# Kernel tuning notes

Hardware: AMD Instinct MI355X
Metric: run time of the kernel (lower is better)

## Reference

```python
import jax, jax.numpy as jnp
from jax import lax
import numpy as np

D_MODEL = 2048
BATCH = 8
SEQ = 2048
DEPTH = 4

GRID_W = 64
CTX_LEN = 256
EPS = 1e-6

CONV_W = 4
CONV_LEFT = 2

LRU_WIDTH = D_MODEL // 2
LRU_BLOCKS = 16
LRU_BLOCK = LRU_WIDTH // LRU_BLOCKS
LRU_C = 8.0

HEAD_DIM = 128
ATT_HEADS = D_MODEL // 256
ATT_KV_HEADS = 2
ATT_GROUP = ATT_HEADS // ATT_KV_HEADS
ATT_WIDTH = ATT_HEADS * HEAD_DIM
KV_WIDTH = ATT_KV_HEADS * HEAD_DIM
WINDOW = 128
ATT_BLOCK = 128
ROPE_THETA = 10000.0

SSD_WIDTH = D_MODEL // 2
SSD_HEAD_DIM = 64
SSD_HEADS = SSD_WIDTH // SSD_HEAD_DIM
SSD_GROUPS = 2
SSD_HPG = SSD_HEADS // SSD_GROUPS
SSD_STATE = 128
SSD_CHUNK = 128
SSD_BC = SSD_GROUPS * SSD_STATE
SSD_CONV_CH = SSD_WIDTH + 2 * SSD_BC

MIX_WIDTH = LRU_WIDTH + ATT_WIDTH + SSD_WIDTH
IN_SIZES = (LRU_WIDTH, LRU_WIDTH, ATT_WIDTH, KV_WIDTH, KV_WIDTH, ATT_WIDTH, SSD_CONV_CH, SSD_WIDTH, SSD_HEADS)
IN_WIDTH = sum(IN_SIZES)


def rmsnorm(x, w):
    xf = x.astype(jnp.float32)
    y = xf * lax.rsqrt(jnp.mean(xf * xf, axis=-1, keepdims=True) + EPS)
    return (y * w.astype(jnp.float32)).astype(x.dtype)


def modulation(cond, ada_w, ada_b):
    m = jax.nn.silu(cond) @ ada_w + ada_b
    return jnp.split(m, 3, axis=-1)


def split_cols(p):
    idx, acc = [], 0
    for s in IN_SIZES[:-1]:
        acc += s
        idx.append(acc)
    return jnp.split(p, idx, axis=-1)


def dwconv_centred(x, w, b):
    ch = x.shape[-1]
    y = lax.conv_general_dilated(x, w[:, None, :], window_strides=(1,),
                                 padding=[(CONV_LEFT, CONV_W - 1 - CONV_LEFT)],
                                 dimension_numbers=('NWC', 'WIO', 'NWC'),
                                 feature_group_count=ch)
    return y + b


def maybe_flip(t, rev):
    return jnp.flip(t, axis=1) if rev else t


def rope_2d(n_lat):
    rows = n_lat // GRID_W
    row = jnp.repeat(jnp.arange(rows), GRID_W).astype(jnp.float32)
    col = jnp.tile(jnp.arange(GRID_W), rows).astype(jnp.float32)
    n_freq = HEAD_DIM // 4
    inv = ROPE_THETA ** (-jnp.arange(n_freq, dtype=jnp.float32) / n_freq)
    ang = jnp.concatenate([row[:, None] * inv, col[:, None] * inv], axis=-1)
    return jnp.cos(ang), jnp.sin(ang)


def apply_rope(x, cos, sin):
    x1, x2 = jnp.split(x, 2, axis=-1)
    c = cos[None, :, None, :].astype(x.dtype)
    s = sin[None, :, None, :].astype(x.dtype)
    return jnp.concatenate([x1 * c - x2 * s, x1 * s + x2 * c], axis=-1)


def linear_scan(a, b, reverse):
    def combine(l, r):
        al, bl = l
        ar, br = r
        return al * ar, ar * bl + br
    _, h = lax.associative_scan(combine, (a, b), axis=1, reverse=reverse)
    return h


def rglru_scan(xc, w_a, b_a, w_x, b_x, lam, h0, reverse):
    bsz, L, W = xc.shape
    xf = xc.astype(jnp.float32)
    xb = xf.reshape(bsz, L, LRU_BLOCKS, LRU_BLOCK)
    r = jax.nn.sigmoid(jnp.einsum('blhi,hij->blhj', xb, w_a.astype(jnp.float32)).reshape(bsz, L, W) + b_a)
    i = jax.nn.sigmoid(jnp.einsum('blhi,hij->blhj', xb, w_x.astype(jnp.float32)).reshape(bsz, L, W) + b_x)
    log_a = -LRU_C * r * jax.nn.softplus(-lam.astype(jnp.float32))
    a = jnp.exp(log_a)
    b = jnp.sqrt(-jnp.expm1(2.0 * log_a)) * (i * xf)
    first = L - 1 if reverse else 0
    b = b.at[:, first].add(a[:, first] * h0)
    h = linear_scan(a, b, reverse)
    h_last = h[:, 0] if reverse else h[:, -1]
    return h, h_last


def rglru_mixer(xc, xl, conv_w, conv_b, ga_w, ga_b, gx_w, gx_b, lam):
    xc = dwconv_centred(xc, conv_w, conv_b)
    xl = dwconv_centred(xl, conv_w, conv_b)
    bsz = xl.shape[0]
    outs_c, outs_l = [], []
    for d, rev in enumerate((False, True)):
        h0 = jnp.zeros((bsz, LRU_WIDTH), jnp.float32)
        h_c, hc_last = rglru_scan(xc, ga_w[d], ga_b[d], gx_w[d], gx_b[d], lam[d], h0, rev)
        h_l, _ = rglru_scan(xl, ga_w[d], ga_b[d], gx_w[d], gx_b[d], lam[d], hc_last, rev)
        outs_c.append(h_c)
        outs_l.append(h_l)
    return (outs_c[0] + outs_c[1]).astype(xc.dtype), (outs_l[0] + outs_l[1]).astype(xl.dtype)


def window_attention(qc, kc, vc, ql, kl, vl, sink):
    bsz, S = ql.shape[:2]
    C = kc.shape[1]
    nb = S // ATT_BLOCK
    scale = HEAD_DIM ** -0.5
    sink_f = sink.astype(jnp.float32).reshape(ATT_KV_HEADS, ATT_GROUP)
    qb = ql.reshape(bsz, nb, ATT_BLOCK, ATT_KV_HEADS, ATT_GROUP, HEAD_DIM)
    pad = ((0, 0), (ATT_BLOCK, ATT_BLOCK), (0, 0), (0, 0))
    kp = jnp.pad(kl, pad).reshape(bsz, nb + 2, ATT_BLOCK, ATT_KV_HEADS, HEAD_DIM)
    vp = jnp.pad(vl, pad).reshape(bsz, nb + 2, ATT_BLOCK, ATT_KV_HEADS, HEAD_DIM)
    kb = jnp.concatenate([kp[:, :-2], kp[:, 1:-1], kp[:, 2:]], axis=2)
    vb = jnp.concatenate([vp[:, :-2], vp[:, 1:-1], vp[:, 2:]], axis=2)
    s_lat = jnp.einsum('bnqkgd,bnjkd->bnkgqj', qb, kb).astype(jnp.float32) * scale
    s_ctx = jnp.einsum('bnqkgd,bckd->bnkgqc', qb, kc).astype(jnp.float32) * scale
    qpos = jnp.arange(nb)[:, None] * ATT_BLOCK + jnp.arange(ATT_BLOCK)[None]
    kpos = jnp.arange(nb)[:, None] * ATT_BLOCK - ATT_BLOCK + jnp.arange(3 * ATT_BLOCK)[None]
    rel = qpos[:, :, None] - kpos[:, None, :]
    valid = (jnp.abs(rel) <= WINDOW) & (kpos[:, None, :] >= 0) & (kpos[:, None, :] < S)
    s_lat = jnp.where(valid[None, :, None, None], s_lat, -jnp.inf)
    sink_l = jnp.broadcast_to(sink_f[None, None, :, :, None, None], s_lat.shape[:-1] + (1,))
    p = jax.nn.softmax(jnp.concatenate([s_lat, s_ctx, sink_l], axis=-1), axis=-1)
    nk = 3 * ATT_BLOCK
    p_lat = p[..., :nk].astype(vl.dtype)
    p_ctx = p[..., nk:nk + C].astype(vl.dtype)
    o_l = jnp.einsum('bnkgqj,bnjkd->bnqkgd', p_lat, vb) + jnp.einsum('bnkgqc,bckd->bnqkgd', p_ctx, vc)
    o_l = o_l.reshape(bsz, S, ATT_WIDTH)
    qcg = qc.reshape(bsz, C, ATT_KV_HEADS, ATT_GROUP, HEAD_DIM)
    s_cc = jnp.einsum('bqkgd,bckd->bkgqc', qcg, kc).astype(jnp.float32) * scale
    sink_c = jnp.broadcast_to(sink_f[None, :, :, None, None], s_cc.shape[:-1] + (1,))
    pc = jax.nn.softmax(jnp.concatenate([s_cc, sink_c], axis=-1), axis=-1)[..., :C].astype(vc.dtype)
    o_c = jnp.einsum('bkgqc,bckd->bqkgd', pc, vc).reshape(bsz, C, ATT_WIDTH)
    return o_c, o_l


def ssd_chunked(x, dt, A, Bm, Cm, h0):
    bsz, L = x.shape[:2]
    Q = SSD_CHUNK
    nc = L // Q
    G, R = SSD_GROUPS, SSD_HPG
    x = x.astype(jnp.float32).reshape(bsz, nc, Q, G, R, SSD_HEAD_DIM)
    dt = dt.reshape(bsz, nc, Q, G, R)
    Bm = Bm.astype(jnp.float32).reshape(bsz, nc, Q, G, SSD_STATE)
    Cm = Cm.astype(jnp.float32).reshape(bsz, nc, Q, G, SSD_STATE)
    Acs = jnp.cumsum(dt * A.reshape(G, R), axis=2)
    A_last = Acs[:, :, -1]
    seg = Acs[:, :, :, None] - Acs[:, :, None, :]
    tril = jnp.tril(jnp.ones((Q, Q), bool))[:, :, None, None]
    decay = jnp.exp(jnp.where(tril, seg, -jnp.inf))
    CB = jnp.einsum('bcign,bcjgn->bcijg', Cm, Bm)
    Wm = CB[..., None] * decay * dt[:, :, None]
    y_diag = jnp.einsum('bcijgr,bcjgrp->bcigrp', Wm, x)
    w_state = jnp.exp(A_last[:, :, None] - Acs) * dt
    states = jnp.einsum('bcjgn,bcjgrp->bcgrpn', Bm, x * w_state[..., None])
    def step(h, inp):
        dec, st = inp
        return jnp.exp(dec)[..., None, None] * h + st, h
    h_final, h_in = lax.scan(step, h0, (jnp.moveaxis(A_last, 1, 0), jnp.moveaxis(states, 1, 0)))
    h_in = jnp.moveaxis(h_in, 0, 1)
    y_off = jnp.einsum('bcign,bcgrpn->bcigrp', Cm, h_in) * jnp.exp(Acs)[..., None]
    y = (y_diag + y_off).reshape(bsz, L, SSD_HEADS, SSD_HEAD_DIM)
    return y, h_final


def ssd_prep(xbc, conv_w, conv_b):
    xbc = jax.nn.silu(dwconv_centred(xbc, conv_w, conv_b))
    xs, Bm, Cm = jnp.split(xbc, [SSD_WIDTH, SSD_WIDTH + SSD_BC], axis=-1)
    bsz, L = xs.shape[:2]
    return (xs.reshape(bsz, L, SSD_HEADS, SSD_HEAD_DIM),
            Bm.reshape(bsz, L, SSD_GROUPS, SSD_STATE),
            Cm.reshape(bsz, L, SSD_GROUPS, SSD_STATE))


def ssd_mixer(xbc_c, z_c, dt_c, xbc_l, z_l, dt_l, conv_w, conv_b, dt_bias, A_log, D_skip, norm_w):
    xc, Bc, Cc = ssd_prep(xbc_c, conv_w, conv_b)
    xl, Bl, Cl = ssd_prep(xbc_l, conv_w, conv_b)
    bsz = xl.shape[0]
    Df = D_skip.astype(jnp.float32)[:, None]
    y_c = Df * xc.astype(jnp.float32)
    y_l = Df * xl.astype(jnp.float32)
    for d, rev in enumerate((False, True)):
        A = -jnp.exp(A_log[d].astype(jnp.float32))
        dtc = jax.nn.softplus(dt_c.astype(jnp.float32) + dt_bias[d])
        dtl = jax.nn.softplus(dt_l.astype(jnp.float32) + dt_bias[d])
        h0 = jnp.zeros((bsz, SSD_GROUPS, SSD_HPG, SSD_HEAD_DIM, SSD_STATE), jnp.float32)
        yc_d, hc = ssd_chunked(maybe_flip(xc, rev), maybe_flip(dtc, rev), A,
                               maybe_flip(Bc, rev), maybe_flip(Cc, rev), h0)
        yl_d, _ = ssd_chunked(maybe_flip(xl, rev), maybe_flip(dtl, rev), A,
                              maybe_flip(Bl, rev), maybe_flip(Cl, rev), hc)
        y_c = y_c + maybe_flip(yc_d, rev)
        y_l = y_l + maybe_flip(yl_d, rev)
    y_c = y_c.reshape(bsz, -1, SSD_WIDTH).astype(xbc_c.dtype)
    y_l = y_l.reshape(bsz, -1, SSD_WIDTH).astype(xbc_l.dtype)
    return rmsnorm(y_c * jax.nn.silu(z_c), norm_w), rmsnorm(y_l * jax.nn.silu(z_l), norm_w)

# ... rest of the reference not shown
```

## Files before the change

kernel.hip:

```cpp
#include <hip/hip_runtime.h>
#include <hip/hip_cooperative_groups.h>
#include <cstdio>
#include <cstdint>
namespace cg = cooperative_groups;
#define DUP_X1A 0
#define DUP_X1B 0
#define DUP_ATT 0
#define DUP_X3A 0
#define DUP_X3B 0
#define DUP_G1 0
#define DUP_P0 0
#define DUP_NORM 0
#define DUP_SYNC 0
#define DUP_E1 0
#define DUP_SWEEP1 0
#define DUP_G2 0
#define DUP_QK 0
#define E1SEL 0
#define DUP_SWEEP 0
#define DUP_STATES 0
#define DUP_FINAL 0
#define AMODE 0
#define FMODE 0
#define DUP_X1Q 0
// ... 500 lines not shown
            for (int q = 0; q < 16; ++q) { const int tl = seg * 16 + (D == 0 ? q : 15 - q); const float a = sA[tl * 64 + ch], bb = sB[tl * 64 + ch]; A = a * A; Bc = a * Bc + bb; }
            sSA[seg * 64 + ch] = A; sSB[seg * 64 + ch] = Bc;
        }
        lds_barrier();
        {
            float h = carry, cn = carry;
            const int myord = D == 0 ? seg : 7 - seg;
#pragma unroll
            for (int s = 0; s < 8; ++s) { const int sg = D == 0 ? s : 7 - s; const float a = sSA[sg * 64 + ch], bb = sSB[sg * 64 + ch]; cn = a * cn + bb; if (s < myord) h = cn; }
            carry = cn;
#pragma unroll
            for (int q = 0; q < 16; ++q) { const int tl = seg * 16 + (D == 0 ? q : 15 - q); h = sA[tl * 64 + ch] * h + sB[tl * 64 + ch]; sOut[tl * 72 + ch] = f2bf(h); }
        }
        lds_barrier();
#pragma unroll
        for (int k = 0; k < 2; ++k) {
            const int idx = tid + k * 512, rr = idx >> 3, ck = idx & 7;
            const u32x4 hv = *(const u32x4*)(sOut + rr * 72 + ck * 8);
            bf16_t* dst = SCR ? WS_P(p) + (tok0 + rr) * LDP + j * 64 + ck * 8 : WS_MIX(p) + (tok0 + rr) * MIXW + j * 64 + ck * 8;
            if (D == 0) *(u32x4*)dst = hv;
            else {
                const f32x8 a = unpack8(hv), f = unpack8(hfc[k]), g = unpack8(lgc[k]);
                f32x8 o;
#pragma unroll
                for (int e = 0; e < 8; ++e) o[e] = (a[e] + f[e]) * siluf(g[e]);
                *(u32x4*)dst = pack8(o);
            }
        }
    }
}

__device__ __forceinline__ void prep_elem(const Params& p, int l, int G) {
    const int gt = (int)blockIdx.x * 512 + tidx(), NT = G * 512;
    constexpr int NI = (NTOK / 4) * 192;
#pragma unroll 1
    for (int idx = gt; idx < NI; idx += NT) {
        const int tok = (idx / 192) * 4, cgi = idx % 192, b = tok / TPB, t = tok % TPB;
        const int lo = t < 256 ? 0 : 256, hi = t < 256 ? 256 : TPB;
        int col, CS, rs; const float *cw, *cb; bf16_t* dst; bool act;
        if (cgi < 128) { col = C_LX + cgi * 8; cw = p.lru_conv_w + l * 4096 + cgi * 8; CS = 1024; cb = p.lru_conv_b + l * 1024 + cgi * 8; act = false; dst = WS_LXC(p) + (size_t)tok * 1024 + cgi * 8; rs = 1024; }
        else { const int c2 = (cgi - 128) * 8; col = C_XBC + 1024 + c2; cw = p.ssd_conv_w + l * 6144 + 1024 + c2; CS = 1536; cb = p.ssd_conv_b + l * 1536 + 1024 + c2; act = true; dst = WS_SBC(p) + (size_t)tok * 512 + c2; rs = 512; }
        const bf16_t* src = WS_P(p) + (size_t)b * TPB * LDP + col;
        u32x4 raw[7];
#pragma unroll
        for (int r = 0; r < 7; ++r) { const int tt = t - 2 + r; raw[r] = (tt >= lo && tt < hi) ? *(const u32x4*)(src + (size_t)tt * LDP) : (u32x4){0u, 0u, 0u, 0u}; }
        const f32x4 b0 = *(const f32x4*)cb, b1 = *(const f32x4*)(cb + 4);
        f32x8 acc[4];
#pragma unroll
        for (int o = 0; o < 4; ++o) { acc[o][0] = b0.x; acc[o][1] = b0.y; acc[o][2] = b0.z; acc[o][3] = b0.w; acc[o][4] = b1.x; acc[o][5] = b1.y; acc[o][6] = b1.z; acc[o][7] = b1.w; }
#pragma unroll
        for (int k = 0; k < 4; ++k) {
            const f32x4 w0 = *(const f32x4*)(cw + k * CS), w1 = *(const f32x4*)(cw + k * CS + 4);
#pragma unroll
            for (int o = 0; o < 4; ++o) {
                const f32x8 v = unpack8(raw[o + k]);
                acc[o][0] += w0.x * v[0]; acc[o][1] += w0.y * v[1]; acc[o][2] += w0.z * v[2]; acc[o][3] += w0.w * v[3];
                acc[o][4] += w1.x * v[4]; acc[o][5] += w1.y * v[5]; acc[o][6] += w1.z * v[6]; acc[o][7] += w1.w * v[7];
            }
        }
#pragma unroll
        for (int o = 0; o < 4; ++o) {
            if (act) {
#pragma unroll
                for (int e = 0; e < 8; ++e) acc[o][e] = siluf(acc[o][e]);
            }
            *(u32x4*)(dst + (size_t)o * rs) = pack8(acc[o]);
        }
    }
}
struct PrepTile { int col0, ch0, t0, lo, hi, conv; const bf16_t* Pb; bf16_t* dst; };
__device__ __forceinline__ PrepTile prep_tile_decode(const Params& p, int item) {
    PrepTile T;
    const int t24 = item % 24, bc = item / 24, c = bc % NCH, b = bc / NCH;
    T.t0 = c * 128; T.Pb = WS_P(p) + (size_t)b * TPB * LDP; T.ch0 = 0; T.conv = t24 < 20;
    if (t24 < 16) { T.ch0 = t24 * 64; T.col0 = C_XBC + T.ch0; T.dst = WS_SXT(p) + ((size_t)((b * 18 + c) * 16 + t24)) * 8192; }
    else if (t24 < 20) { const int q = t24 - 16, g = q >> 1, nh = q & 1; T.ch0 = 1024 + g * 128 + nh * 64; T.col0 = C_XBC + T.ch0; T.dst = WS_SBT(p) + ((size_t)((b * 18 + c) * 2 + g)) * 16384 + (size_t)nh * 64 * 128; }
    else { const int q = t24 - 20, kh = q >> 1, dh = q & 1; T.col0 = C_V + kh * 128 + dh * 64; T.dst = WS_VT(p) + ((size_t)((b * 18 + c) * 2 + kh)) * 16384 + (size_t)dh * 64 * 128; }
    T.lo = T.t0 < 256 ? 0 : 256; T.hi = T.t0 < 256 ? 256 : TPB;
    return T;
}
__device__ __forceinline__ void prep_tile_load(const PrepTile& T, int tid, u32x4 (&raw)[2][4]) {
#pragma unroll
    for (int k = 0; k < 2; ++k) {
        const int idx = tid + k * 512, cgi = idx & 7, t = T.t0 + (idx >> 3);
#pragma unroll
        for (int q = 0; q < 4; ++q) {
            const int tt = T.conv ? t - 2 + q : t;
            const bool ok = T.conv ? (tt >= T.lo && tt < T.hi) : (q == 2);
            raw[k][q] = ok ? *(const u32x4*)(T.Pb + (size_t)tt * LDP + T.col0 + cgi * 8) : (u32x4){0u, 0u, 0u, 0u};
        }
    }
}
__device__ __forceinline__ void prep_tile_finish(const Params& p, int l, const PrepTile& T, int tid, const u32x4 (&raw)[2][4], unsigned char* shm) {
    bf16_t* sT = (bf16_t*)shm;
    const float* cw = p.ssd_conv_w + l * 6144 + T.ch0; const float* cb = p.ssd_conv_b + l * 1536 + T.ch0;
    lds_barrier();
#pragma unroll
    for (int k = 0; k < 2; ++k) {
        const int idx = tid + k * 512, cgi = idx & 7, tl = idx >> 3;
        f32x8 acc;
        if (T.conv) {
            const f32x4 b0 = *(const f32x4*)(cb + cgi * 8), b1 = *(const f32x4*)(cb + cgi * 8 + 4);
            acc[0] = b0.x; acc[1] = b0.y; acc[2] = b0.z; acc[3] = b0.w; acc[4] = b1.x; acc[5] = b1.y; acc[6] = b1.z; acc[7] = b1.w;
#pragma unroll
            for (int q = 0; q < 4; ++q) {
                const f32x8 v = unpack8(raw[k][q]);
                const f32x4 w0 = *(const f32x4*)(cw + q * 1536 + cgi * 8), w1 = *(const f32x4*)(cw + q * 1536 + cgi * 8 + 4);
                acc[0] += w0.x * v[0]; acc[1] += w0.y * v[1]; acc[2] += w0.z * v[2]; acc[3] += w0.w * v[3];
                acc[4] += w1.x * v[4]; acc[5] += w1.y * v[5]; acc[6] += w1.z * v[6]; acc[7] += w1.w * v[7];
            }
#pragma unroll
            for (int e = 0; e < 8; ++e) acc[e] = siluf(acc[e]);
        } else acc = unpack8(raw[k][2]);
#pragma unroll
        for (int e = 0; e < 8; ++e) sT[(cgi * 8 + e) * 130 + tl] = f2bf(acc[e]);
    }
    lds_barrier();
#pragma unroll
    for (int k = 0; k < 2; ++k) {
        const int idx = tid + k * 512, r = idx >> 4, ck = idx & 15;
        const unsigned* sp = (const unsigned*)(sT + r * 130 + ck * 8);
        u32x4 o; o.x = sp[0]; o.y = sp[1]; o.z = sp[2]; o.w = sp[3];
        *(u32x4*)(T.dst + r * 128 + ck * 8) = o;
    }
}
__device__ __forceinline__ void prep_tiles(const Params& p, int l, int bid, int G, unsigned char* shm) {
    const int tid = tidx();
    if (bid >= 3456) return;
    u32x4 raw[2][4], nraw[2][4];
    { const PrepTile T0 = prep_tile_decode(p, bid); prep_tile_load(T0, tid, raw); }
#pragma unroll 1
    for (int it = bid; it < 3456; it += G) {
        const bool more = it + G < 3456;
        if (more) { const PrepTile Tn = prep_tile_decode(p, it + G); prep_tile_load(Tn, tid, nraw); }
        { const PrepTile T = prep_tile_decode(p, it); prep_tile_finish(p, l, T, tid, raw, shm); }
        if (more) {
#pragma unroll
            for (int k = 0; k < 2; ++k)
#pragma unroll
                for (int q = 0; q < 4; ++q) raw[k][q] = nraw[k][q];
        }
    }
}
__device__ __forceinline__ void prep_dt_item(const Params& p, int l, int item) {
    const int tid = tidx();
    const int c = item % NCH, b = item / NCH;
    const int col32 = tid >> 4, h = col32 >> 1, d = col32 & 1, lane16 = tid & 15, seg = d == 0 ? lane16 : 15 - lane16;
    const float A = -__expf(p.ssd_A_log[(l * 2 + d) * 16 + h]), bias = p.ssd_dt_bias[(l * 2 + d) * 16 + h];
    const float* src = WS_DTP(p) + ((size_t)b * TPB + c * 128) * 16 + h;
    float dtv[8], cs[8], run = 0.f;
    float rawv[8];
#pragma unroll
    for (int q = 0; q < 8; ++q) { const int j = seg * 8 + (d == 0 ? q : 7 - q); rawv[q] = src[j * 16]; }
#pragma unroll
    for (int q = 0; q < 8; ++q) { dtv[q] = softplusf(rawv[q] + bias); run += dtv[q] * A; cs[q] = run; }
    float incl = run;
#pragma unroll
    for (int off = 1; off < 16; off <<= 1) { const float v = __shfl_up(incl, off, 16); if (lane16 >= off) incl += v; }
    const float excl = incl - run;
    float* dta = WS_DTA(p) + ((size_t)(b * 18 + c) * 128) * 32 + col32;
    float* acs = WS_ACS(p) + ((size_t)(b * 18 + c) * 128) * 32 + col32;
#pragma unroll
    for (int q = 0; q < 8; ++q) { const int j = seg * 8 + (d == 0 ? q : 7 - q); dta[j * 32] = dtv[q]; acs[j * 32] = cs[q] + excl; }
    if (lane16 == 15) WS_AL(p)[((b * 2 + d) * 18 + c) * 16 + h] = incl;
}
__device__ __forceinline__ void ssd_states_item(const Params& p, int l, int item, unsigned char* shm) {
    const int tid = tidx(), lane = tid & 63, wave = tid >> 6;
    const int g = item & 1, hh0 = ((item >> 1) & 1) * 4, bc = item >> 2, c = bc % NCH, b = bc / NCH;
    bf16_t* sBT = (bf16_t*)shm; bf16_t* sXw = (bf16_t*)(shm + 34816);
    float* sDt = (float*)(shm + 69632); float* sAcs = (float*)(shm + 77824); bf16_t* sO = (bf16_t*)(shm + 86016); float* sWg = (float*)(shm + 120832);
    const bf16_t* xt = WS_SXT(p) + ((size_t)((b * 18 + c) * 16 + g * 8)) * 8192;
    const bf16_t* btp = WS_SBT(p) + ((size_t)((b * 18 + c) * 2 + g)) * 16384;
    lds_barrier();
    {
        const size_t o = ((size_t)(b * 18 + c) * 128 + (tid >> 2)) * 32 + g * 16 + (tid & 3) * 4;
        const f32x4 vdt = *(const f32x4*)(WS_DTA(p) + o), vac = *(const f32x4*)(WS_ACS(p) + o);
        u32x4 bt[4];
#pragma unroll
        for (int k = 0; k < 4; ++k) { const int idx = tid + k * 512; bt[k] = *(const u32x4*)(btp + (idx >> 4) * 128 + (idx & 15) * 8); }
        *(f32x4*)(sDt + (tid >> 2) * 16 + (tid & 3) * 4) = vdt; *(f32x4*)(sAcs + (tid >> 2) * 16 + (tid & 3) * 4) = vac;
#pragma unroll
        for (int k = 0; k < 4; ++k) { const int idx = tid + k * 512; *(u32x4*)(sBT + (idx >> 4) * 136 + (idx & 15) * 8) = bt[k]; }
    }
    u32x4 xr[2];
#pragma unroll
    for (int k = 0; k < 2; ++k) { const int idx = tid + k * 512; xr[k] = *(const u32x4*)(xt + (size_t)hh0 * 8192 + (idx >> 4) * 128 + (idx & 15) * 8); }
    lds_barrier();
#pragma unroll
    for (int k = 0; k < 4; ++k) { const int idx = tid + k * 512, jj = idx >> 4, col = idx & 15; const float al = (col & 1) == 0 ? sAcs[127 * 16 + col] : sAcs[col]; sWg[col * 128 + jj] = __expf(al - sAcs[jj * 16 + col]) * sDt[jj * 16 + col]; }
#pragma unroll 1
    for (int hh = hh0; hh < hh0 + 4; ++hh) {
        const int h = g * 8 + hh;
        u32x4 xn[2] = {xr[0], xr[1]};
        if (hh < hh0 + 3) {
#pragma unroll
            for (int k = 0; k < 2; ++k) { const int idx = tid + k * 512; xn[k] = *(const u32x4*)(xt + (size_t)(hh + 1) * 8192 + (idx >> 4) * 128 + (idx & 15) * 8); }
        }
        lds_barrier();
#pragma unroll
        for (int k = 0; k < 2; ++k) {
            const int idx = tid + k * 512, pp = idx >> 4, j8 = (idx & 15) * 8;
            const f32x8 xv = unpack8(xr[k]);
#pragma unroll
            for (int d = 0; d < 2; ++d) {
                const f32x4 w0 = *(const f32x4*)(sWg + (hh * 2 + d) * 128 + j8), w1 = *(const f32x4*)(sWg + (hh * 2 + d) * 128 + j8 + 4);
                f32x8 o;
                o[0] = xv[0] * w0.x; o[1] = xv[1] * w0.y; o[2] = xv[2] * w0.z; o[3] = xv[3] * w0.w; o[4] = xv[4] * w1.x; o[5] = xv[5] * w1.y; o[6] = xv[6] * w1.z; o[7] = xv[7] * w1.w;
                *(u32x4*)(sXw + d * 8704 + pp * 136 + j8) = pack8(o);
            }
        }
        lds_barrier();
        const int mi = wave & 1, nj = wave >> 1;
#pragma unroll
        for (int d = 0; d < 2; ++d) {
            f32x16 acc;
#pragma unroll
            for (int r = 0; r < 16; ++r) acc[r] = 0.f;
            mm32<128>(acc, sXw + d * 8704 + mi * 32 * 136, 136, sBT + nj * 32 * 136, 136, lane);
#pragma unroll
            for (int r = 0; r < 16; ++r) sO[d * 8704 + (mi * 32 + rowmap32(r, lane)) * 136 + nj * 32 + (lane & 31)] = f2bf(acc[r]);
        }
        lds_barrier();
#pragma unroll
        for (int d = 0; d < 2; ++d) {
            bf16_t* base = WS_ST(p) + ((size_t)((b * 2 + d) * 18 + c) * 16 + h) * 8192;
#pragma unroll
            for (int k = 0; k < 2; ++k) { const int idx = tid + k * 512; *(u32x4*)(base + idx * 8) = *(const u32x4*)(sO + d * 8704 + (idx >> 4) * 136 + (idx & 15) * 8); }
        }
        xr[0] = xn[0]; xr[1] = xn[1];
    }
}
__device__ __forceinline__ void ssd_recur_item(const Params& p, int item) {
    const int tid = tidx();
    const int d = item & 1, h = (item >> 1) & 15, b = item >> 5;
    u32x4 s0[NCH], s1[NCH]; float ev[NCH];
#pragma unroll
    for (int pos = 0; pos < NCH; ++pos) {
        const int c = chunk_at(d, pos);
        const bf16_t* ptr = WS_ST(p) + ((size_t)((b * 2 + d) * 18 + c) * 16 + h) * 8192 + tid * 16;
        s0[pos] = *(const u32x4*)ptr; s1[pos] = *(const u32x4*)(ptr + 8);
        ev[pos] = WS_AL(p)[((b * 2 + d) * 18 + c) * 16 + h];
    }
    f32x8 h0, h1;
#pragma unroll
    for (int e = 0; e < 8; ++e) { h0[e] = 0.f; h1[e] = 0.f; }
#pragma unroll
    for (int pos = 0; pos < NCH; ++pos) {
        const int c = chunk_at(d, pos);
        bf16_t* ptr = WS_ST(p) + ((size_t)((b * 2 + d) * 18 + c) * 16 + h) * 8192 + tid * 16;
        *(u32x4*)ptr = pack8(h0); *(u32x4*)(ptr + 8) = pack8(h1);
        const float e = __expf(ev[pos]);
        h0 = h0 * e + unpack8(s0[pos]); h1 = h1 * e + unpack8(s1[pos]);
    }
}
template <int MODE>
__device__ __forceinline__ void ssd_final_item(const Params& p, int l, int item, unsigned char* shm) {
    const int tid = tidx(), lane = tid & 63, wave = tid >> 6;
    const int g = item & 1, hh0 = ((item >> 1) & 1) * 4, bc = item >> 2, c = bc % NCH, b = bc / NCH, t0 = c * 128;
    const size_t tok0 = (size_t)b * TPB + t0;
    bf16_t* sC = (bf16_t*)shm; bf16_t* sBW = (bf16_t*)(shm + 34816); bf16_t* sXT = (bf16_t*)(shm + 69632); bf16_t* sH = (bf16_t*)(shm + 87040);
    float* sDt = (float*)(shm + 104448); float* sAcs = (float*)(shm + 112640);
    bf16_t* sY = sBW;
    const bf16_t* xt = WS_SXT(p) + ((size_t)((b * 18 + c) * 16 + g * 8)) * 8192;
    const bf16_t* zt = WS_P(p) + tok0 * LDP + C_Z + g * 512;
    const bf16_t* hin0 = WS_ST(p) + ((size_t)((b * 2 + 0) * 18 + c) * 16 + g * 8) * 8192;
    const bf16_t* hin1 = WS_ST(p) + ((size_t)((b * 2 + 1) * 18 + c) * 16 + g * 8) * 8192;
    lds_barrier();
    u32x4 xr[2], zr[2], h0r[2];
    {
        const size_t o = ((size_t)(b * 18 + c) * 128 + (tid >> 2)) * 32 + g * 16 + (tid & 3) * 4;
        const f32x4 vdt = *(const f32x4*)(WS_DTA(p) + o), vac = *(const f32x4*)(WS_ACS(p) + o);
        u32x4 cr[4], br[4];
#pragma unroll
        for (int k = 0; k < 4; ++k) { const int idx = tid + k * 512; const bf16_t* s = WS_SBC(p) + (tok0 + (idx >> 4)) * 512 + g * 128 + (idx & 15) * 8; br[k] = *(const u32x4*)s; cr[k] = *(const u32x4*)(s + 256); }
#pragma unroll
        for (int k = 0; k < 2; ++k) {
            const int idx = tid + k * 512;
            xr[k] = *(const u32x4*)(xt + (size_t)hh0 * 8192 + (idx >> 4) * 128 + (idx & 15) * 8);
            zr[k] = *(const u32x4*)(zt + (size_t)(idx >> 3) * LDP + hh0 * 64 + (idx & 7) * 8);
            h0r[k] = *(const u32x4*)(hin0 + (size_t)hh0 * 8192 + idx * 8);
        }
        *(f32x4*)(sDt + (tid >> 2) * 16 + (tid & 3) * 4) = vdt; *(f32x4*)(sAcs + (tid >> 2) * 16 + (tid & 3) * 4) = vac;
#pragma unroll
        for (int k = 0; k < 4; ++k) { const int idx = tid + k * 512; *(u32x4*)(sC + (idx >> 4) * 136 + (idx & 15) * 8) = cr[k]; *(u32x4*)(sBW + (idx >> 4) * 136 + (idx & 15) * 8) = br[k]; }
    }
    lds_barrier();
    const int cmi = wave >> 1, cnj0 = (wave & 1) * 2;
    f32x16 cb0, cb1;
#pragma unroll
    for (int r = 0; r < 16; ++r) { cb0[r] = 0.f; cb1[r] = 0.f; }
    mm32<128>(cb0, sC + cmi * 32 * 136, 136, sBW + cnj0 * 32 * 136, 136, lane);
    mm32<128>(cb1, sC + cmi * 32 * 136, 136, sBW + (cnj0 + 1) * 32 * 136, 136, lane);
    const int ymi = wave & 3, ynj = wave >> 2;
#pragma unroll 1
    for (int hh = hh0; hh < hh0 + 4; ++hh) {
        const int h = g * 8 + hh;
        lds_barrier();
#pragma unroll
        for (int k = 0; k < 2; ++k) { const int idx = tid + k * 512; *(u32x4*)(sXT + (idx >> 4) * 136 + (idx & 15) * 8) = xr[k]; *(u32x4*)(sH + (idx >> 4) * 136 + (idx & 15) * 8) = h0r[k]; }
        u32x4 h1r[2];
#pragma unroll
        for (int k = 0; k < 2; ++k) h1r[k] = *(const u32x4*)(hin1 + (size_t)hh * 8192 + (tid + k * 512) * 8);
        f32x16 yacc;
#pragma unroll
        for (int r = 0; r < 16; ++r) yacc[r] = 0.f;
#pragma unroll 1
        for (int d = 0; d < 2; ++d) {
            const int col = hh * 2 + d;
            if (d == 1) {
                lds_barrier();
#pragma unroll
                for (int k = 0; k < 2; ++k) { const int idx = tid + k * 512; *(u32x4*)(sH + (idx >> 4) * 136 + (idx & 15) * 8) = h1r[k]; }
            }
            if (MODE < 2) {
                float aci[16];
#pragma unroll
                for (int r = 0; r < 16; ++r) aci[r] = sAcs[(cmi * 32 + rowmap32(r, lane)) * 16 + col];
#pragma unroll
                for (int tt = 0; tt < 2; ++tt) {
                    const int jg = (cnj0 + tt) * 32 + (lane & 31);
                    const float acj = sAcs[jg * 16 + col], dtj = sDt[jg * 16 + col];
                    const int dj0 = jg - cmi * 32 - 4 * (lane >> 5), dj = d == 0 ? dj0 : -dj0;
#pragma unroll
                    for (int r = 0; r < 16; ++r) {
                        const int ro = (r & 3) + 8 * (r >> 2);
                        const int sd = d == 0 ? dj - ro : dj + ro;
                        float arg = aci[r] - acj; arg = sd <= 0 ? arg : -INFINITY;
                        const float cbv = tt == 0 ? cb0[r] : cb1[r];
                        sBW[(cmi * 32 + rowmap32(r, lane)) * 136 + jg] = f2bf(cbv * __expf(arg) * dtj);
                    }
                }
            }
            lds_barrier();
            f32x16 ad, ao;
#pragma unroll
            for (int r = 0; r < 16; ++r) { ad[r] = 0.f; ao[r] = 0.f; }
            if (MODE < 3) { mm32<128>(ad, sBW + ymi * 32 * 136, 136, sXT + ynj * 32 * 136, 136, lane);
            mm32<128>(ao, sC + ymi * 32 * 136, 136, sH + ynj * 32 * 136, 136, lane); }
#pragma unroll
            for (int r = 0; r < 16; ++r) { const int ig = ymi * 32 + rowmap32(r, lane); yacc[r] += ad[r] + __expf(sAcs[ig * 16 + col]) * ao[r]; }
            if (d == 0 && hh < hh0 + 3) {
#pragma unroll
                for (int k = 0; k < 2; ++k) {
                    const int idx = tid + k * 512;
                    xr[k] = *(const u32x4*)(xt + (size_t)(hh + 1) * 8192 + (idx >> 4) * 128 + (idx & 15) * 8);
                    h0r[k] = *(const u32x4*)(hin0 + (size_t)(hh + 1) * 8192 + idx * 8);
                }
            }
        }
        const float Dh = p.ssd_D[l * 16 + h];
        const int pl = ynj * 32 + (lane & 31);
#pragma unroll
        for (int r = 0; r < 16; ++r) { const int ig = ymi * 32 + rowmap32(r, lane); yacc[r] += Dh * bf2f(sXT[pl * 136 + ig]); }
        lds_barrier();
#pragma unroll
        for (int r = 0; r < 16; ++r) { const int ig = ymi * 32 + rowmap32(r, lane); sY[ig * 72 + pl] = f2bf(yacc[r]); }
        lds_barrier();
#pragma unroll
        for (int k = 0; k < 2; ++k) {
            const int idx = tid + k * 512, rr = idx >> 3, pk = idx & 7;
            const f32x8 yv = unpack8(*(const u32x4*)(sY + rr * 72 + pk * 8)), zv = unpack8(zr[k]);
            f32x8 o;
#pragma unroll
            for (int e = 0; e < 8; ++e) o[e] = yv[e] * siluf(zv[e]);
            if (MODE < 1) *(u32x4*)(WS_MIX(p) + (tok0 + rr) * MIXW + 2048 + h * 64 + pk * 8) = pack8(o); else asm volatile("" :: "v"(o[0]), "v"(o[7]));
        }
        if (hh < hh0 + 3) {
#pragma unroll
            for (int k = 0; k < 2; ++k) { const int idx = tid + k * 512; zr[k] = *(const u32x4*)(zt + (size_t)(idx >> 3) * LDP + (hh + 1) * 64 + (idx & 7) * 8); }
        }
    }
}
__device__ __forceinline__ void ssd_norm_phase(const Params& p, int l, int G) {
    const int lane = tidx() & 63, wave = tidx() >> 6;
    for (int row = blockIdx.x * 8 + wave; row < NTOK; row += G * 8) {
        bf16_t* rp = WS_MIX(p) + (size_t)row * MIXW + 2048;
        f32x8 v0 = unpack8(*(const u32x4*)(rp + lane * 8)), v1 = unpack8(*(const u32x4*)(rp + 512 + lane * 8));
        float ss = 0.f;
#pragma unroll
        for (int e = 0; e < 8; ++e) ss += v0[e] * v0[e] + v1[e] * v1[e];
        ss = wave_sum(ss);
        const float rstd = rsqrtf(ss * (1.f / 1024.f) + 1e-6f);
        const float* nw = p.ssd_norm_w + l * 1024;
#pragma unroll
        for (int e = 0; e < 8; ++e) { v0[e] = v0[e] * rstd * nw[lane * 8 + e]; v1[e] = v1[e] * rstd * nw[512 + lane * 8 + e]; }
        *(u32x4*)(rp + lane * 8) = pack8(v0); *(u32x4*)(rp + 512 + lane * 8) = pack8(v1);
    }
}

template <int MODE>
__device__ __forceinline__ void attn_item(const Params& p, int l, int item, unsigned char* shm) {
    const int tid = tidx(), lane = tid & 63, wave = tid >> 6, fr = lane & 15, fq = lane >> 4;
    const int hp = item & 3, bq = item >> 2, qblk = bq % NCH, b = bq / NCH, kh = hp >> 1;
    const bf16_t* P = WS_P(p);
    bf16_t* sK = (bf16_t*)shm; bf16_t* sVT = (bf16_t*)(shm + 34816); bf16_t* sPw = (bf16_t*)(shm + 69632) + wave * (2 * 16 * 136);
    const size_t tokq0 = (size_t)b * TPB + qblk * 128;
    bf16x8 aq[2][4];
#pragma unroll
    for (int hd = 0; hd < 2; ++hd)
#pragma unroll
        for (int kk = 0; kk < 4; ++kk) aq[hd][kk] = *(const bf16x8*)(P + (tokq0 + wave * 16 + fr) * LDP + C_Q + (hp * 2 + hd) * 128 + kk * 32 + 8 * fq);
    float m[2][4], ls[2][4]; f32x4 O[2][8];
#pragma unroll
    for (int hd = 0; hd < 2; ++hd) {
        const float sink = p.att_sink[l * 8 + hp * 2 + hd];
#pragma unroll
        for (int r = 0; r < 4; ++r) { m[hd][r] = sink; ls[hd][r] = 1.f; }
#pragma unroll
        for (int nd = 0; nd < 8; ++nd) O[hd][nd] = (f32x4){0.f, 0.f, 0.f, 0.f};
    }
    const int nlat = qblk - 2;
    const int kb_lo = nlat - 1 < 0 ? 0 : nlat - 1, kb_hi = nlat + 1 > 15 ? 15 : nlat + 1;
    const int ntl = qblk < 2 ? 2 : 2 + (kb_hi - kb_lo + 1);
    u32x4 kr[4], vr[4];
    const bf16_t* vtb = WS_VT(p) + ((size_t)(b * 18) * 2 + kh) * 16384;
    {
        const bf16_t* kbase = P + ((size_t)b * TPB) * LDP + C_K + kh * 128;
#pragma unroll
        for (int k = 0; k < 4; ++k) { const int idx = tid + k * 512; kr[k] = *(const u32x4*)(kbase + (size_t)(idx >> 4) * LDP + (idx & 15) * 8); vr[k] = *(const u32x4*)(vtb + idx * 8); }
    }
#pragma unroll 1
    for (int ti = 0; ti < ntl; ++ti) {
        const bool masked = ti >= 2; const int kb = kb_lo + (ti - 2);
        lds_barrier();
#pragma unroll
        for (int k = 0; k < 4; ++k) {
            const int idx = tid + k * 512;
            *(u32x4*)(sK + (idx >> 4) * 136 + (idx & 15) * 8) = kr[k];
            *(u32x4*)(sVT + (idx >> 4) * 136 + (idx & 15) * 8) = vr[k];
        }
        if (ti + 1 < ntl) {
            const int tn = ti + 1, t0n = tn < 2 ? tn * 128 : 256 + (kb_lo + (tn - 2)) * 128;
            const bf16_t* kbase = P + ((size_t)b * TPB + t0n) * LDP + C_K + kh * 128;
            const bf16_t* vtn = vtb + (size_t)(t0n >> 7) * 32768;
#pragma unroll
            for (int k = 0; k < 4; ++k) { const int idx = tid + k * 512; kr[k] = *(const u32x4*)(kbase + (size_t)(idx >> 4) * LDP + (idx & 15) * 8); vr[k] = *(const u32x4*)(vtn + idx * 8); }
        }
        lds_barrier();
#pragma unroll 1
        for (int hf = 0; hf < 2; ++hf) {
            f32x4 s[2][4];
#pragma unroll
            for (int nt = 0; nt < 4; ++nt) {
                s[0][nt] = (f32x4){0.f, 0.f, 0.f, 0.f}; s[1][nt] = (f32x4){0.f, 0.f, 0.f, 0.f};
#pragma unroll
                for (int kk = 0; kk < 4; ++kk) {
                    const bf16x8 bk = *(const bf16x8*)(sK + ((hf * 4 + nt) * 16 + fr) * 136 + kk * 32 + 8 * fq);
                    s[0][nt] = __builtin_amdgcn_mfma_f32_16x16x32_bf16(aq[0][kk], bk, s[0][nt], 0, 0, 0);
                    s[1][nt] = __builtin_amdgcn_mfma_f32_16x16x32_bf16(aq[1][kk], bk, s[1][nt], 0, 0, 0);
                }
                __builtin_amdgcn_sched_barrier(0);
            }
            if (masked) {
#pragma unroll
                for (int nt = 0; nt < 4; ++nt)
#pragma unroll
                    for (int r = 0; r < 4; ++r) { const int rel = (nlat * 128 + wave * 16 + fq * 4 + r) - (kb * 128 + (hf * 4 + nt) * 16 + fr); if (rel > 128 || rel < -128) { s[0][nt][r] = -INFINITY; s[1][nt][r] = -INFINITY; } }
            }
#pragma unroll
            for (int hd = 0; hd < 2; ++hd) {
                float alpha[4];
#pragma unroll
                for (int r = 0; r < 4; ++r) {
                    float mx = fmaxf(fmaxf(s[hd][0][r], s[hd][1][r]), fmaxf(s[hd][2][r], s[hd][3][r]));
                    mx = row16_max(mx);
                    const float mn = fmaxf(m[hd][r], mx);
                    alpha[r] = __expf(m[hd][r] - mn); m[hd][r] = mn;
                    float rs = 0.f;
#pragma unroll
                    for (int nt = 0; nt < 4; ++nt) { const float pv = __expf(s[hd][nt][r] - mn); s[hd][nt][r] = pv; rs += pv; }
                    rs = row16_sum(rs);
                    ls[hd][r] = ls[hd][r] * alpha[r] + rs;
                }
#pragma unroll
                for (int nd = 0; nd < 8; ++nd) { O[hd][nd].x *= alpha[0]; O[hd][nd].y *= alpha[1]; O[hd][nd].z *= alpha[2]; O[hd][nd].w *= alpha[3]; }
#pragma unroll
                for (int nt = 0; nt < 4; ++nt)
#pragma unroll
                    for (int r = 0; r < 4; ++r) sPw[hd * (16 * 136) + (fq * 4 + r) * 136 + nt * 16 + fr] = f2bf(s[hd][nt][r]);
            }
            asm volatile("s_waitcnt lgkmcnt(0)" ::: "memory");
#pragma unroll
            for (int kk = 0; kk < 2; ++kk) {
                const bf16x8 ap0 = *(const bf16x8*)(sPw + fr * 136 + kk * 32 + 8 * fq);
                const bf16x8 ap1 = *(const bf16x8*)(sPw + 16 * 136 + fr * 136 + kk * 32 + 8 * fq);
#pragma unroll
                for (int nd = 0; nd < 8; ++nd) {
                    const bf16x8 bv = *(const bf16x8*)(sVT + (nd * 16 + fr) * 136 + hf * 64 + kk * 32 + 8 * fq);
                    O[0][nd] = __builtin_amdgcn_mfma_f32_16x16x32_bf16(ap0, bv, O[0][nd], 0, 0, 0);
                    O[1][nd] = __builtin_amdgcn_mfma_f32_16x16x32_bf16(ap1, bv, O[1][nd], 0, 0, 0);
                    if (nd == 3) __builtin_amdgcn_sched_barrier(0);
                }
                __builtin_amdgcn_sched_barrier(0);
            }
            asm volatile("s_waitcnt lgkmcnt(0)" ::: "memory");
        }
    }
#pragma unroll
    for (int hd = 0; hd < 2; ++hd) {
        const int hq = hp * 2 + hd;
        u32x4 agr[4];
#pragma unroll
        for (int k = 0; k < 4; ++k) { const int idx = tid + k * 512; agr[k] = *(const u32x4*)(P + (tokq0 + (idx >> 4)) * LDP + C_AG + hq * 128 + (idx & 15) * 8); }
        lds_barrier();
#pragma unroll
        for (int r = 0; r < 4; ++r) {
            const float il = __builtin_amdgcn_rcpf(ls[hd][r]);
#pragma unroll
            for (int nd = 0; nd < 8; ++nd) sK[(wave * 16 + fq * 4 + r) * 136 + nd * 16 + fr] = f2bf(O[hd][nd][r] * il);
        }
        lds_barrier();
#pragma unroll
        for (int k = 0; k < 4; ++k) {
            const int idx = tid + k * 512, rr = idx >> 4, ck = idx & 15;
            const f32x8 ov = unpack8(*(const u32x4*)(sK + rr * 136 + ck * 8)), gv = unpack8(agr[k]);
            f32x8 o;
#pragma unroll
            for (int e = 0; e < 8; ++e) o[e] = ov[e] * siluf(gv[e]);
            *(u32x4*)(WS_MIX(p) + (tokq0 + rr) * MIXW + 1024 + hq * 128 + ck * 8) = pack8(o);
        }
    }
}

#define XB_TMO      128
#define XB_XCNT(j)  (256  + 64 * (j))
#define XB_XSUB(j)  (1280 + 64 * (j))
#define XB_XGEN(j)  (2304 + 64 * (j))
#define XB_TOP      3328
#define XB_TOPGEN   3392
#define XCD_BAR_WORDS 3456
#define XB_SPIN_CAP (1u << 18)
#define LAS __attribute__((address_space(3)))
__device__ __forceinline__ unsigned xb_ld(unsigned* p)              { return __hip_atomic_load(p, __ATOMIC_RELAXED, __HIP_MEMORY_SCOPE_AGENT); }
__device__ __forceinline__ unsigned xb_add(unsigned* p, unsigned v) { return __hip_atomic_fetch_add(p, v, __ATOMIC_RELAXED, __HIP_MEMORY_SCOPE_AGENT); }
__device__ __forceinline__ unsigned xb_xcc_id() { return (unsigned)__builtin_amdgcn_s_getreg((3 << 11) | 20) & 0xFu; }
#define XB_SPIN(cond, bar) do { unsigned _sp = 0; while (cond) { __builtin_amdgcn_s_sleep(1); \
    if ((++_sp & 255u) == 0u) { if (xb_ld(&(bar)[XB_TMO])) break; if (_sp > XB_SPIN_CAP) { atomicAdd(&(bar)[XB_TMO], 1u); break; } } } } while (0)
struct XcdBarrier { unsigned* bar; unsigned x; volatile LAS unsigned* st; };
__device__ __forceinline__ XcdBarrier xcd_barrier_post(unsigned* bar, volatile LAS unsigned* st) {
    XcdBarrier b; b.bar = bar; b.x = xb_xcc_id(); b.st = st;
    if (tidx() == 0) (void)xb_add(&bar[XB_XCNT(b.x)], 1u);
    return b;
}
__device__ __forceinline__ void xcd_barrier_complete(unsigned* bar, unsigned x, unsigned& nloc, unsigned& nx) {
    const unsigned G = gridDim.x * gridDim.y * gridDim.z;
    unsigned sum, cnt, mine, sp = 0u;
    for (;;) {
        sum = 0u; cnt = 0u; mine = 0u;
#pragma unroll
        for (unsigned j = 0; j < 16; ++j) { const unsigned c = xb_ld(&bar[XB_XCNT(j)]); sum += c; cnt += (c > 0u) ? 1u : 0u; mine = (j == x) ? c : mine; }
        if (sum == G) break;
        __builtin_amdgcn_s_sleep(1);
        if ((++sp & 255u) == 0u) { if (xb_ld(&bar[XB_TMO])) break; if (sp > XB_SPIN_CAP) { atomicAdd(&bar[XB_TMO], 1u); break; } }
    }
    nloc = mine > 0u ? mine : 1u; nx = cnt > 0u ? cnt : 1u;
}
__device__ __forceinline__ void xcd_barrier(const XcdBarrier& b) {
    asm volatile("s_waitcnt vmcnt(0)" ::: "memory");
    __syncthreads();
    if (tidx() == 0) {
        unsigned* bar = b.bar;
        __builtin_amdgcn_s_waitcnt(0);
        unsigned nloc = b.st[0], nx = b.st[1];
        if (nloc == 0u) { xcd_barrier_complete(bar, b.x, nloc, nx); b.st[0] = nloc; b.st[1] = nx; }
        const unsigned old = xb_add(&bar[XB_XSUB(b.x)], 1u);
        const unsigned gen = old / nloc;
        if (old + 1u == (gen + 1u) * nloc) {
            __builtin_amdgcn_fence(__ATOMIC_RELEASE, "agent");
            asm volatile("s_waitcnt vmcnt(0)" ::: "memory");
            const unsigned og = xb_add(&bar[XB_TOP], 1u);
            const unsigned tg = og / nx;
            if (og + 1u == (tg + 1u) * nx) xb_add(&bar[XB_TOPGEN], 1u);
            else XB_SPIN(xb_ld(&bar[XB_TOPGEN]) == tg, bar);
            __builtin_amdgcn_fence(__ATOMIC_ACQUIRE, "agent");
            xb_add(&bar[XB_XGEN(b.x)], 1u);
            asm volatile("s_waitcnt vmcnt(0)" ::: "memory");
        } else {
            XB_SPIN(xb_ld(&bar[XB_XGEN(b.x)]) == gen, bar);
            __builtin_amdgcn_fence(__ATOMIC_ACQUIRE, "agent");
            asm volatile("s_waitcnt vmcnt(0)" ::: "memory");
        }
    }
    __syncthreads();
}


#define QUEUE_LOOP(ctr, NITEMS, BODY) do { \
    volatile LAS unsigned* _mb = (volatile LAS unsigned*)(shm + LDS_CTL + 8); \
    int it = bid; \
    while (it < (NITEMS)) { \
        unsigned _nx = 0u; if (tidx() == 0) _nx = xb_add((ctr), 1u) + (unsigned)G; \
        BODY; \
        __syncthreads(); \
        if (tidx() == 0) _mb[0] = _nx; \
        __syncthreads(); \
        it = (int)_mb[0]; \
    } } while (0)

__global__ __launch_bounds__(512) void mega(Params p) {
    extern __shared__ __attribute__((aligned(16))) unsigned char shm[];
    cg::grid_group grid = cg::this_grid();
    const int G = (int)gridDim.x, bid = (int)blockIdx.x;
    if (tidx() < 4) ((volatile LAS unsigned*)(shm + LDS_CTL))[tidx()] = 0u;
    __syncthreads();
    unsigned* qctr = (unsigned*)(p.ws + OFF_BAR) + 3584;
    const XcdBarrier xb = xcd_barrier_post((unsigned*)(p.ws + OFF_BAR), (volatile LAS unsigned*)(shm + LDS_CTL));
    for (int rep = 0; rep < 1 + DUP_P0; ++rep) phase0(p, shm, G);
    grid.sync();
#pragma unroll 1
    for (int l = 0; l < 4; ++l) {
        for (int rep = 0; rep < 1 + DUP_NORM; ++rep) norm_phase(p, l, G);
        xcd_barrier(xb);
        {
            pg8::Gemm g{WS_U(p), WS_WTIN(p) + (size_t)l * 7424 * 2048, NTOK, 7168, 2048};
            pg8::Order S; S.init(72, 28, G, bid, 0);
            EpiG1 E{WS_P(p)};
            for (int rep = 0; rep < 1 + DUP_G1; ++rep) pg8::gemm_phase<EpiG1, pg8::Order>((PG8_LAS unsigned char*)shm, g, S, E);
            {
                const int tq = tidx(), wave = tq >> 6, lane = tq & 63, fr = lane & 15, fq = lane >> 4;
                for (int wu = bid * 8 + wave; wu < NTOK / 16; wu += G * 8) {
                    const bf16_t* ap = WS_U(p) + (size_t)(wu * 16 + fr) * 2048 + 8 * fq;
                    const bf16_t* bp = WS_WTIN(p) + ((size_t)l * 7424 + 7168 + fr) * 2048 + 8 * fq;
                    f32x4 acc = (f32x4){0.f, 0.f, 0.f, 0.f};
#pragma unroll 8
                    for (int kk = 0; kk < 64; ++kk) { const bf16x8 a = *(const bf16x8*)(ap + kk * 32), bq = *(const bf16x8*)(bp + kk * 32); acc = __builtin_amdgcn_mfma_f32_16x16x32_bf16(a, bq, acc, 0, 0, 0); }
#pragma unroll
                    for (int r = 0; r < 4; ++r) WS_DTP(p)[(size_t)(wu * 16 + fq * 4 + r) * 16 + fr] = acc[r];
                }
            }
        }
        for (int rep = 0; rep < 1 + DUP_SYNC; ++rep) xcd_barrier(xb);
        for (int rep = 0; rep < 1 + DUP_E1; ++rep) {
            if (rep == 0 || E1SEL == 0 || E1SEL == 1) for (int it = bid; it < 144; it += G) prep_dt_item(p, l, it);
            if (rep == 0 || E1SEL == 0 || E1SEL == 2) { __syncthreads(); prep_tiles(p, l, bid, G, shm); }
            if (rep == 0 || E1SEL == 0 || E1SEL == 3) prep_elem(p, l, G);
        }
        { const int tq = tidx(), wave = tq >> 6, lane = tq & 63; for (int row = bid * 8 + wave; row < NTOK; row += G * 8) qkprep_row<0>(p, l, row, lane);
#if DUP_QK
          for (int row = bid * 8 + wave; row < NTOK; row += G * 8) qkprep_row<1>(p, l, row, lane);
#endif
        }
        xcd_barrier(xb);
        QUEUE_LOOP(qctr + (l * 3 + 0) * 64, 128 + 576, { if (it < 128) lru_sweep_item<0>(p, l, it, shm); else ssd_states_item(p, l, it - 128, shm); });
#if DUP_X1Q
        __syncthreads(); QUEUE_LOOP(qctr + (12 + l * 3 + 0) * 64, 128 + 576, { if (it < 128) lru_sweep_item<0>(p, l, it, shm); else ssd_states_item(p, l, it - 128, shm); });
#endif
#if DUP_SWEEP
        __syncthreads(); for (int it = bid; it < 128; it += G) lru_sweep_item<0>(p, l, it, shm);
#endif
#if DUP_STATES
        __syncthreads(); for (int it = bid; it < 256; it += G) ssd_states_item(p, l, it, shm);
// ... 58 lines not shown
```

Before: 5.758 ms.

## Merge forward and reverse SSD intra-chunk masks into one combined matrix

The bidirectional SSD intra-chunk step previously built two masked decay matrices, one per direction, and ran two diagonal matmuls against the chunk inputs. They are now merged into a single matrix: the lower triangle takes the forward decay, the upper triangle takes the reverse decay, and the diagonal gets an extra reverse term. This leaves one diagonal matmul plus two state-contribution matmuls per head. It cuts one 128x128 MFMA matmul, one matrix-build pass and some barriers per head. The cost is a little more per-element select logic, and correctness depends on the diagonal term matching the reference.

```diff
diff --git a/kernel.hip b/kernel.hip
--- a/kernel.hip
+++ b/kernel.hip
@@ -826,51 +826,57 @@
 #pragma unroll
         for (int k = 0; k < 2; ++k) h1r[k] = *(const u32x4*)(hin1 + (size_t)hh * 8192 + (tid + k * 512) * 8);
         f32x16 yacc;
-#pragma unroll
-        for (int r = 0; r < 16; ++r) yacc[r] = 0.f;
-#pragma unroll 1
-        for (int d = 0; d < 2; ++d) {
-            const int col = hh * 2 + d;
-            if (d == 1) {
-                lds_barrier();
-#pragma unroll
-                for (int k = 0; k < 2; ++k) { const int idx = tid + k * 512; *(u32x4*)(sH + (idx >> 4) * 136 + (idx & 15) * 8) = h1r[k]; }
-            }
-            if (MODE < 2) {
-                float aci[16];
-#pragma unroll
-                for (int r = 0; r < 16; ++r) aci[r] = sAcs[(cmi * 32 + rowmap32(r, lane)) * 16 + col];
-#pragma unroll
-                for (int tt = 0; tt < 2; ++tt) {
-                    const int jg = (cnj0 + tt) * 32 + (lane & 31);
-                    const float acj = sAcs[jg * 16 + col], dtj = sDt[jg * 16 + col];
-                    const int dj0 = jg - cmi * 32 - 4 * (lane >> 5), dj = d == 0 ? dj0 : -dj0;
-#pragma unroll
-                    for (int r = 0; r < 16; ++r) {
-                        const int ro = (r & 3) + 8 * (r >> 2);
-                        const int sd = d == 0 ? dj - ro : dj + ro;
-                        float arg = aci[r] - acj; arg = sd <= 0 ? arg : -INFINITY;
-                        const float cbv = tt == 0 ? cb0[r] : cb1[r];
-                        sBW[(cmi * 32 + rowmap32(r, lane)) * 136 + jg] = f2bf(cbv * __expf(arg) * dtj);
-                    }
+        const int colf = hh * 2, colr = hh * 2 + 1;
+        if (MODE < 2) {
+            float acif[16], acir[16];
+#pragma unroll
+            for (int r = 0; r < 16; ++r) { const int ig = cmi * 32 + rowmap32(r, lane); acif[r] = sAcs[ig * 16 + colf]; acir[r] = sAcs[ig * 16 + colr]; }
+#pragma unroll
+            for (int tt = 0; tt < 2; ++tt) {
+                const int jg = (cnj0 + tt) * 32 + (lane & 31);
+                const float acjf = sAcs[jg * 16 + colf], dtjf = sDt[jg * 16 + colf], acjr = sAcs[jg * 16 + colr], dtjr = sDt[jg * 16 + colr];
+                const int dj0 = jg - cmi * 32 - 4 * (lane >> 5);
+#pragma unroll
+                for (int r = 0; r < 16; ++r) {
+                    const int sd = dj0 - ((r & 3) + 8 * (r >> 2));
+                    const bool fwd = sd <= 0;
+                    const float arg = fwd ? acif[r] - acjf : acir[r] - acjr, sc = fwd ? dtjf : dtjr;
+                    const float cbv = tt == 0 ? cb0[r] : cb1[r];
+                    float val = cbv * __expf(arg) * sc;
+                    val += sd == 0 ? cbv * dtjr : 0.f;
+                    sBW[(cmi * 32 + rowmap32(r, lane)) * 136 + jg] = f2bf(val);
                 }
             }
-            lds_barrier();
+        }
+        lds_barrier();
+        {
             f32x16 ad, ao;
 #pragma unroll
             for (int r = 0; r < 16; ++r) { ad[r] = 0.f; ao[r] = 0.f; }
             if (MODE < 3) { mm32<128>(ad, sBW + ymi * 32 * 136, 136, sXT + ynj * 32 * 136, 136, lane);
             mm32<128>(ao, sC + ymi * 32 * 136, 136, sH + ynj * 32 * 136, 136, lane); }
 #pragma unroll
-            for (int r = 0; r < 16; ++r) { const int ig = ymi * 32 + rowmap32(r, lane); yacc[r] += ad[r] + __expf(sAcs[ig * 16 + col]) * ao[r]; }
-            if (d == 0 && hh < hh0 + 3) {
-#pragma unroll
-                for (int k = 0; k < 2; ++k) {
-                    const int idx = tid + k * 512;
-                    xr[k] = *(const u32x4*)(xt + (size_t)(hh + 1) * 8192 + (idx >> 4) * 128 + (idx & 15) * 8);
-                    h0r[k] = *(const u32x4*)(hin0 + (size_t)(hh + 1) * 8192 + idx * 8);
-                }
-            }
+            for (int r = 0; r < 16; ++r) { const int ig = ymi * 32 + rowmap32(r, lane); yacc[r] = ad[r] + __expf(sAcs[ig * 16 + colf]) * ao[r]; }
+        }
+        if (hh < hh0 + 3) {
+#pragma unroll
+            for (int k = 0; k < 2; ++k) {
+                const int idx = tid + k * 512;
+                xr[k] = *(const u32x4*)(xt + (size_t)(hh + 1) * 8192 + (idx >> 4) * 128 + (idx & 15) * 8);
+                h0r[k] = *(const u32x4*)(hin0 + (size_t)(hh + 1) * 8192 + idx * 8);
+            }
+        }
+        lds_barrier();
+#pragma unroll
+        for (int k = 0; k < 2; ++k) { const int idx = tid + k * 512; *(u32x4*)(sH + (idx >> 4) * 136 + (idx & 15) * 8) = h1r[k]; }
+        lds_barrier();
+        {
+            f32x16 ao;
+#pragma unroll
+            for (int r = 0; r < 16; ++r) ao[r] = 0.f;
+            if (MODE < 3) mm32<128>(ao, sC + ymi * 32 * 136, 136, sH + ynj * 32 * 136, 136, lane);
+#pragma unroll
+            for (int r = 0; r < 16; ++r) { const int ig = ymi * 32 + rowmap32(r, lane); yacc[r] += __expf(sAcs[ig * 16 + colr]) * ao[r]; }
         }
         const float Dh = p.ssd_D[l * 16 + h];
         const int pl = ynj * 32 + (lane & 31);
```

New measurement: 5.683 ms. Within noise of the previous version (-1.3%).
